# Kernel tuning notes

Hardware: AMD Instinct MI355X
Metric: run time of the kernel (lower is better)

## Reference

```python
"""Hybrid bidirectional diffusion / flow-matching backbone over latent tokens with a context prefix.

Inputs:
  x      (BATCH, SEQ, D_MODEL)      noisy latent tokens, flattened grid, row = t // GRID_W, col = t % GRID_W
  c      (BATCH, D_MODEL)           per-sample conditioning (timestep + pooled condition)
  ctx    (BATCH, CTX_LEN, D_MODEL)  context tokens (un-noised prefix, no positions)
  c_ctx  (D_MODEL,)                 learned modulation vector for context tokens
  plus per-layer parameters (stacked per mixer type).
Layer i uses mixer (i mod 3): 0 = Fourier token mixing, 1 = bidirectional mLSTM, 2 = grouped-query
attention with 2-D axial rotary positions. Each layer: RMSNorm -> adaLN shift/scale -> mixer branch
(gated by SiLU path) -> out projection -> adaLN-gated residual add. Output: final RMSNorm of the
latent stream, shape (BATCH, SEQ, D_MODEL).
"""
import functools
import jax, jax.numpy as jnp
from jax import lax

D_MODEL = 2048
BATCH = 16
SEQ = 2048
DEPTH = 4

GRID_W = 64
CTX_LEN = 256
N_MIXERS = 3
EPS = 1e-6

F_GROUPS = 4
M_HEADS = 8
M_DQK = D_MODEL // (2 * M_HEADS)
M_DV = D_MODEL // M_HEADS
M_QK = M_HEADS * M_DQK
M_V = M_HEADS * M_DV
M_CHUNK = 64
M_IN = 2 * M_QK + 3 * M_V + 4 * M_HEADS
A_HEADS = 16
A_KV = 4
A_HD = 128
A_GROUP = A_HEADS // A_KV
A_Q = A_HEADS * A_HD
A_KVW = A_KV * A_HD
A_IN = 2 * A_Q + 2 * A_KVW
A_BLOCK = 128
A_ROT_AXIS = A_HD // 2
ROPE_THETA = 10000.0

N_FNET = (DEPTH + 2) // 3
N_MLSTM = (DEPTH + 1) // 3
N_ATTN = DEPTH // 3


def _rmsnorm(x, g):
    x32 = x.astype(jnp.float32)
    y = x32 * lax.rsqrt(jnp.mean(x32 * x32, axis=-1, keepdims=True) + EPS)
    return (y * g.astype(jnp.float32)).astype(x.dtype)


def _fourier_mix(h):
    B, T, D = h.shape
    hg = h.astype(jnp.float32).reshape(B, T, F_GROUPS, D // F_GROUPS)
    y = jnp.fft.fft2(hg, axes=(1, 3), norm='ortho').real
    return y.reshape(B, T, D).astype(h.dtype)


def _fnet_branch(h, w_gate, w_out):
    return (_fourier_mix(h) * jax.nn.silu(h @ w_gate)) @ w_out


def _mlstm_chunk(carry, xs, emit):
    C, n, m = carry
    q, k, v, ig, lf = xs
    L = lf.shape[-1]
    b = jnp.cumsum(lf, axis=-1)
    b_end = b[..., -1]
    g = b_end[..., None] - b + ig
    m_new = jnp.maximum(b_end + m, jnp.max(g, axis=-1))
    w = jnp.exp(g - m_new[..., None])
    decay = jnp.exp(b_end + m - m_new)
    C_new = decay[..., None, None] * C + jnp.einsum('bhsd,bhse->bhde', k * w[..., None], v)
    n_new = decay[..., None] * n + jnp.einsum('bhs,bhsd->bhd', w, k)
    if not emit:
        return (C_new, n_new, m_new), None
    order = jnp.tril(jnp.ones((L, L), dtype=bool))
    dmat = jnp.where(order, b[..., :, None] - b[..., None, :] + ig[..., None, :], -jnp.inf)
    inter = b + m[..., None]
    m_t = jnp.maximum(inter, jnp.max(dmat, axis=-1))
    s = jnp.einsum('bhtd,bhsd->bhts', q, k) * jnp.exp(dmat - m_t[..., None])
    a = jnp.exp(inter - m_t)
    num = a[..., None] * jnp.einsum('bhtd,bhde->bhte', q, C) + jnp.einsum('bhts,bhse->bhte', s, v)
    den = a * jnp.einsum('bhtd,bhd->bht', q, n) + jnp.sum(s, axis=-1)
    h = num / jnp.maximum(jnp.abs(den), jnp.exp(-m_t))[..., None]
    return (C_new, n_new, m_new), h


def _mlstm_scan(q, k, v, ig, lf, state, emit):
    B, NH, T, _ = q.shape
    nc = T // M_CHUNK

    def to_chunks(a):
        a = a.reshape(a.shape[:2] + (nc, M_CHUNK) + a.shape[3:])
        return jnp.moveaxis(a, 2, 0)

    xs = (to_chunks(q), to_chunks(k), to_chunks(v), to_chunks(ig), to_chunks(lf))
    state, h = lax.scan(functools.partial(_mlstm_chunk, emit=emit), state, xs)
    if emit:
        h = jnp.moveaxis(h, 0, 2).reshape(B, NH, T, M_DV)
    return state, h


def _mlstm_bidir(q, k, v, ig_f, lf_f, ig_b, lf_b, st_f, st_b, emit):
    st_f, h_f = _mlstm_scan(q, k, v, ig_f, lf_f, st_f, emit)
    flip = lambda a: jnp.flip(a, axis=2)
    st_b, h_b = _mlstm_scan(flip(q), flip(k), flip(v), flip(ig_b), flip(lf_b), st_b, emit)
    h = (h_f + flip(h_b)) if emit else None
    return st_f, st_b, h


def _mlstm_branch(h_lat, h_ctx, w_in, b_gate, hn, w_out, ctx_out):
    f32 = jnp.float32
    idx = [M_QK, 2 * M_QK, 2 * M_QK + M_V, 2 * M_QK + 2 * M_V, 2 * M_QK + 2 * M_V + 4 * M_HEADS]

    def project(h):
        B, T, _ = h.shape
        q, k, v, o, g, z = jnp.split(h @ w_in, idx, axis=-1)
        heads = lambda a, d: a.reshape(B, T, M_HEADS, d).transpose(0, 2, 1, 3).astype(f32)
        q = heads(q, M_DQK) * (M_DQK ** -0.5)
        k = heads(k, M_DQK)
        v = heads(v, M_DV)
        g = (g.astype(f32) + b_gate.astype(f32)).reshape(B, T, 4, M_HEADS).transpose(2, 0, 3, 1)
        ig_f, fg_f, ig_b, fg_b = g[0], g[1], g[2], g[3]
        scan_in = (q, k, v, ig_f, jax.nn.log_sigmoid(fg_f), ig_b, jax.nn.log_sigmoid(fg_b))
        return scan_in, o, z

    def finish(h, o, z):
        B, _, T, _ = h.shape
        h = h.transpose(0, 2, 1, 3)
        y = jax.nn.sigmoid(o.astype(f32)).reshape(B, T, M_HEADS, M_DV) * h
        y = _rmsnorm(y, hn.reshape(M_HEADS, M_DV)).reshape(B, T, M_V).astype(z.dtype)
        return (y * jax.nn.silu(z)) @ w_out

    B = h_ctx.shape[0]
    zero = (jnp.zeros((B, M_HEADS, M_DQK, M_DV), f32), jnp.zeros((B, M_HEADS, M_DQK), f32),
            jnp.zeros((B, M_HEADS), f32))
    ctx_in, o_c, z_c = project(h_ctx)
    st_f, st_b, h_c = _mlstm_bidir(*ctx_in, zero, zero, emit=ctx_out)
    lat_in, o_x, z_x = project(h_lat)
    _, _, h_x = _mlstm_bidir(*lat_in, st_f, st_b, emit=True)
    y_lat = finish(h_x, o_x, z_x)
    y_ctx = finish(h_c, o_c, z_c) if ctx_out else None
    return y_lat, y_ctx


def _rope_tables(T):
    rows = T // GRID_W
    r = jnp.repeat(jnp.arange(rows), GRID_W).astype(jnp.float32)
    col = jnp.tile(jnp.arange(GRID_W), rows).astype(jnp.float32)
    freqs = ROPE_THETA ** (-jnp.arange(0, A_ROT_AXIS, 2, dtype=jnp.float32) / A_ROT_AXIS)
    ang = jnp.concatenate([r[:, None] * freqs, col[:, None] * freqs], axis=-1)
    return jnp.cos(ang), jnp.sin(ang)


def _rope(x, cos, sin):
    x32 = x.astype(jnp.float32).reshape(x.shape[:-1] + (A_HD // 2, 2))
    x0, x1 = x32[..., 0], x32[..., 1]
    c = cos[None, :, None, :]
    s = sin[None, :, None, :]
    out = jnp.stack([x0 * c - x1 * s, x0 * s + x1 * c], axis=-1).reshape(x.shape)
    return out.astype(x.dtype)


def _attend(q, k, v):
    B, Tq = q.shape[:2]
    nb = Tq // A_BLOCK
    qb = jnp.moveaxis(q.reshape((B, nb, A_BLOCK) + q.shape[2:]), 1, 0)

    def one(qblk):
        s = jnp.einsum('bqkgd,bskd->bkgqs', qblk, k).astype(jnp.float32) * (A_HD ** -0.5)
        p = jax.nn.softmax(s, axis=-1).astype(v.dtype)
        return jnp.einsum('bkgqs,bskd->bqkgd', p, v)

    o = lax.map(one, qb)
    return jnp.moveaxis(o, 0, 1).reshape(B, Tq, A_Q)


def _attn_branch(h_lat, h_ctx, w_in, qn, kn, w_out, ctx_out):
    def project(h):
        B, T, _ = h.shape
        q, k, v, z = jnp.split(h @ w_in, [A_Q, A_Q + A_KVW, A_Q + 2 * A_KVW], axis=-1)
        q = _rmsnorm(q.reshape(B, T, A_HEADS, A_HD), qn)
        k = _rmsnorm(k.reshape(B, T, A_KV, A_HD), kn)
        v = v.reshape(B, T, A_KV, A_HD)
        return q, k, v, z

    group = lambda q: q.reshape(q.shape[:2] + (A_KV, A_GROUP, A_HD))
    qc, kc, vc, zc = project(h_ctx)
    qx, kx, vx, zx = project(h_lat)
    cos, sin = _rope_tables(h_lat.shape[1])
    qx = _rope(qx, cos, sin)
    kx = _rope(kx, cos, sin)
    k_all = jnp.concatenate([kx, kc], axis=1)
    v_all = jnp.concatenate([vx, vc], axis=1)
    y_lat = (_attend(group(qx), k_all, v_all) * jax.nn.silu(zx)) @ w_out
    y_ctx = ((_attend(group(qc), kc, vc) * jax.nn.silu(zc)) @ w_out) if ctx_out else None
    return y_lat, y_ctx


def setup_inputs(seed: int = 0) -> dict:
    key = jax.random.key(seed)
    ks = jax.random.split(key, 20)
    D = D_MODEL
    nrm = lambda k, shape, s: jax.random.normal(k, shape, jnp.float32) * s
    f_bias = jnp.linspace(3.0, 6.0, M_HEADS, dtype=jnp.float32)
    base = jnp.stack([jnp.zeros_like(f_bias), f_bias, jnp.zeros_like(f_bias), f_bias])
    b_gate = (base[None] + nrm(ks[11], (N_MLSTM, 4, M_HEADS), 0.1)).reshape(N_MLSTM, 4 * M_HEADS)
    return {
        'x': nrm(ks[0], (BATCH, SEQ, D), 1.0),
        'c': nrm(ks[1], (BATCH, D), 1.0),
        'ctx': nrm(ks[2], (BATCH, CTX_LEN, D), 1.0),
        'c_ctx': nrm(ks[3], (D,), 1.0),
        'ada_w': nrm(ks[4], (DEPTH, D, 3 * D), 0.5 * D ** -0.5),
        'ada_b': nrm(ks[5], (DEPTH, 3 * D), 0.01),
        'norm_g': 1.0 + nrm(ks[6], (DEPTH, D), 0.02),
        'fnet_w_gate': nrm(ks[7], (N_FNET, D, D), D ** -0.5),
        'fnet_w_out': nrm(ks[8], (N_FNET, D, D), D ** -0.5),
        'mlstm_w_in': nrm(ks[9], (N_MLSTM, D, M_IN), D ** -0.5),
        'mlstm_b_gate': b_gate,
        'mlstm_hn': 1.0 + nrm(ks[12], (N_MLSTM, M_V), 0.02),
        'mlstm_w_out': nrm(ks[13], (N_MLSTM, M_V, D), M_V ** -0.5),
        'attn_w_in': nrm(ks[14], (N_ATTN, D, A_IN), D ** -0.5),
        'attn_qn': 1.0 + nrm(ks[15], (N_ATTN, A_HD), 0.02),
        'attn_kn': 1.0 + nrm(ks[16], (N_ATTN, A_HD), 0.02),
        'attn_w_out': nrm(ks[17], (N_ATTN, A_Q, D), A_Q ** -0.5),
        'final_g': 1.0 + nrm(ks[18], (D,), 0.02),
    }


def reference(x, c, ctx, c_ctx, ada_w, ada_b, norm_g, fnet_w_gate, fnet_w_out, mlstm_w_in,
              mlstm_b_gate, mlstm_hn, mlstm_w_out, attn_w_in, attn_qn, attn_kn, attn_w_out, final_g):
    sc = jax.nn.silu(c)
    sc_ctx = jax.nn.silu(c_ctx)
    for i in range(DEPTH):
        kind = i % N_MIXERS
        j = i // N_MIXERS
        ctx_out = i != DEPTH - 1
        shift, scale, gate = jnp.split(sc @ ada_w[i] + ada_b[i], 3, axis=-1)
        hx = _rmsnorm(x, norm_g[i]) * (1.0 + scale[:, None]) + shift[:, None]
        hc = None
        if ctx_out or kind != 0:
            shift_c, scale_c, gate_c = jnp.split(sc_ctx @ ada_w[i] + ada_b[i], 3, axis=-1)
            hc = _rmsnorm(ctx, norm_g[i]) * (1.0 + scale_c) + shift_c
        if kind == 0:
            y_x = _fnet_branch(hx, fnet_w_gate[j], fnet_w_out[j])
            y_c = _fnet_branch(hc, fnet_w_gate[j], fnet_w_out[j]) if ctx_out else None
        elif kind == 1:
            y_x, y_c = _mlstm_branch(hx, hc, mlstm_w_in[j], mlstm_b_gate[j], mlstm_hn[j],
                                     mlstm_w_out[j], ctx_out)
        else:
            y_x, y_c = _attn_branch(hx, hc, attn_w_in[j], attn_qn[j], attn_kn[j],
                                    attn_w_out[j], ctx_out)
        x = x + gate[:, None] * y_x
        if ctx_out:
            ctx = ctx + gate_c * y_c
    return _rmsnorm(x, final_g)
```

## Files before the change

kernel.hip:

```cpp
#include <hip/hip_runtime.h>
#include <hip/hip_cooperative_groups.h>
#include <cstdio>
#include <cstdint>
#include <type_traits>
namespace cg = cooperative_groups;

#define LAS __attribute__((address_space(3)))
#define DI __device__ __forceinline__
typedef unsigned short bf16_t;
typedef short bf16x8 __attribute__((ext_vector_type(8)));
typedef short s16x4 __attribute__((ext_vector_type(4)));
typedef float f32x2 __attribute__((ext_vector_type(2)));
typedef float f32x4 __attribute__((ext_vector_type(4)));
typedef float f32x16 __attribute__((ext_vector_type(16)));
typedef unsigned u32x2 __attribute__((ext_vector_type(2)));
typedef unsigned u32x4 __attribute__((ext_vector_type(4)));
typedef __bf16 bf16v2 __attribute__((ext_vector_type(2)));

constexpr int DM = 2048, NB = 16, TL = 2048, TC = 256, TB = TL + TC, NTOK = NB * TB;
constexpr int NWAVES = 8, NTHREADS = 512;
constexpr float EPS = 1e-6f;
constexpr int MOD_LD = 3 * DM;
constexpr int M_WA_ROWS = 6400, M_WB_ROWS = 3072;
constexpr size_t MiB = 1u << 20;
constexpr size_t WS_SCR_ = 301 * MiB;
constexpr size_t WS_MOD = 0;
constexpr size_t MOD_BYTES = (size_t)4 * 17 * MOD_LD * 4;
constexpr size_t WS_BAR = 1792 * 1024, ZERO_BYTES = 2 * MiB;
constexpr size_t WS_MODI = WS_SCR_ + 700 * MiB, MODI_BYTES = (size_t)4 * 17 * MOD_LD * 8;
constexpr float MODI_SCALE = 1073741824.f, MODI_INV = 9.313225746154785e-10f;
constexpr size_t WS_WFG = 2 * MiB, WS_WFO = 18 * MiB, WS_WMA = 34 * MiB, WS_WMB = 59 * MiB, WS_WMO = 71 * MiB, WS_WAI = 79 * MiB, WS_WAO = 99 * MiB;
constexpr size_t WS_DC = 107 * MiB, WS_DT = 108 * MiB, WS_DT2 = 124 * MiB, WS_CTXS = 125 * MiB, WS_H = 157 * MiB, WS_SCR = 301 * MiB;
constexpr size_t WS_END = 1024 * MiB;
constexpr size_t F_G = 0, F_PQX = 144 * MiB, F_PQC = 400 * MiB, F_A1 = 432 * MiB;
constexpr size_t M_Q = 0, M_K = 72 * MiB, M_KVT = 144 * MiB, M_G32 = 360 * MiB, M_HF = 365 * MiB, M_HB = 509 * MiB, M_SO = 0, M_SZ = 144 * MiB;
constexpr size_t A_Q = 0, A_K = 144 * MiB, A_V = 180 * MiB, A_SZ = 216 * MiB;
static_assert(WS_SCR + M_HB + 144 * MiB <= WS_END, "ws map");
constexpr int LDS_BYTES = 152576 + 1024;

DI unsigned pk2(float a, float b) { f32x2 v = {a, b}; return __builtin_bit_cast(unsigned, __builtin_convertvector(v, bf16v2)); }
DI float bf_lo(unsigned w) { return __uint_as_float(w << 16); }
DI float bf_hi(unsigned w) { return __uint_as_float(w & 0xffff0000u); }
DI float wave_sum(float v) {
#pragma unroll
    for (int o = 1; o < 64; o <<= 1) v += __shfl_xor(v, o);
    return v;
}
DI int otid(int wv) { int t; asm volatile("v_mbcnt_lo_u32_b32 %0, -1, 0\n\tv_mbcnt_hi_u32_b32 %0, -1, %0" : "=v"(t)); return wv * 64 + t; }
DI float siluf(float x) { return x * __builtin_amdgcn_rcpf(1.f + __expf(-x)); }
DI float sigmf(float x) { return __builtin_amdgcn_rcpf(1.f + __expf(-x)); }
DI void st_bf16x8(bf16_t* p, f32x4 a, f32x4 b) { u32x4 w = {pk2(a[0], a[1]), pk2(a[2], a[3]), pk2(b[0], b[1]), pk2(b[2], b[3])}; *(u32x4*)p = w; }
DI void ld_bf16x8(const bf16_t* p, f32x4& a, f32x4& b) { const u32x4 w = *(const u32x4*)p; a = (f32x4){bf_lo(w.x), bf_hi(w.x), bf_lo(w.y), bf_hi(w.y)}; b = (f32x4){bf_lo(w.z), bf_hi(w.z), bf_lo(w.w), bf_hi(w.w)}; }

DI f32x4 ldmod4(const long long* p) { return (f32x4){(float)p[0] * MODI_INV, (float)p[1] * MODI_INV, (float)p[2] * MODI_INV, (float)p[3] * MODI_INV}; }

struct Args { const float* in[18]; float* out; unsigned char* ws; int ph_lo, ph_hi; };

#define XB_TMO      128
#define XB_XCNT(j)  (256  + 64 * (j))
#define XB_XSUB(j)  (1280 + 64 * (j))
#define XB_XGEN(j)  (2304 + 64 * (j))
#define XB_TOP      3328
#define XB_TOPGEN   3392
#define XCD_BAR_WORDS 3456
#define XB_SPIN_CAP (1u << 18)

__device__ __forceinline__ unsigned xb_ld(unsigned* p)              { return __hip_atomic_load(p, __ATOMIC_RELAXED, __HIP_MEMORY_SCOPE_AGENT); }
__device__ __forceinline__ unsigned xb_add(unsigned* p, unsigned v) { return __hip_atomic_fetch_add(p, v, __ATOMIC_RELAXED, __HIP_MEMORY_SCOPE_AGENT); }
__device__ __forceinline__ unsigned xb_xcc_id() { return (unsigned)__builtin_amdgcn_s_getreg((3 << 11) | 20) & 0xFu; }
#define XB_SPIN(cond, bar) do { unsigned _sp = 0; while (cond) { __builtin_amdgcn_s_sleep(1); \
    if ((++_sp & 255u) == 0u) { if (xb_ld(&(bar)[XB_TMO])) break; if (_sp > XB_SPIN_CAP) { atomicAdd(&(bar)[XB_TMO], 1u); break; } } } } while (0)

struct XcdBarrier {
    unsigned* bar; unsigned x;
    volatile LAS unsigned* st;
};

__device__ __forceinline__ XcdBarrier xcd_barrier_post(unsigned* bar, volatile LAS unsigned* st, int wv) {
    XcdBarrier b; b.bar = bar; b.x = xb_xcc_id(); b.st = st;
    if (otid(wv) == 0) (void)xb_add(&bar[XB_XCNT(b.x)], 1u);
    return b;
}
__device__ __forceinline__ void xcd_barrier_complete(unsigned* bar, unsigned x, unsigned& nloc, unsigned& nx) {
    const unsigned G = gridDim.x * gridDim.y * gridDim.z;
    unsigned sum, cnt, mine, sp = 0u;
    for (;;) {
        sum = 0u; cnt = 0u; mine = 0u;
#pragma unroll
        for (unsigned j = 0; j < 16; ++j) { const unsigned c = xb_ld(&bar[XB_XCNT(j)]); sum += c; cnt += (c > 0u) ? 1u : 0u; mine = (j == x) ? c : mine; }
        if (sum == G) break;
        __builtin_amdgcn_s_sleep(1);
        if ((++sp & 255u) == 0u) { if (xb_ld(&bar[XB_TMO])) break; if (sp > XB_SPIN_CAP) { atomicAdd(&bar[XB_TMO], 1u); break; } }
    }
    nloc = mine > 0u ? mine : 1u; nx = cnt > 0u ? cnt : 1u;
}

__device__ __forceinline__ void xcd_barrier(const XcdBarrier& b, int wv) {
    asm volatile("s_waitcnt vmcnt(0)" ::: "memory");
    __syncthreads();
    if (otid(wv) == 0) {
        unsigned* bar = b.bar;
        __builtin_amdgcn_s_waitcnt(0);
        unsigned nloc = b.st[0], nx = b.st[1];
        if (nloc == 0u) { xcd_barrier_complete(bar, b.x, nloc, nx); b.st[0] = nloc; b.st[1] = nx; }
        const unsigned old = xb_add(&bar[XB_XSUB(b.x)], 1u);
        const unsigned gen = old / nloc;
        if (old + 1u == (gen + 1u) * nloc) {
            __builtin_amdgcn_fence(__ATOMIC_RELEASE, "agent");
            asm volatile("s_waitcnt vmcnt(0)" ::: "memory");
            const unsigned og = xb_add(&bar[XB_TOP], 1u);
            const unsigned tg = og / nx;
            if (og + 1u == (tg + 1u) * nx) xb_add(&bar[XB_TOPGEN], 1u);
            else XB_SPIN(xb_ld(&bar[XB_TOPGEN]) == tg, bar);
            __builtin_amdgcn_fence(__ATOMIC_ACQUIRE, "agent");
            xb_add(&bar[XB_XGEN(b.x)], 1u);
            asm volatile("s_waitcnt vmcnt(0)" ::: "memory");
        } else {
            XB_SPIN(xb_ld(&bar[XB_XGEN(b.x)]) == gen, bar);
            __builtin_amdgcn_fence(__ATOMIC_ACQUIRE, "agent");
            asm volatile("s_waitcnt vmcnt(0)" ::: "memory");
        }
    }
    __syncthreads();
}


namespace pg8 {
constexpr int BM = 256, BK = 64, HALF = 128, HTB = HALF * BK * 2, NXCD = 8;
DI int lds_byte(int r, int c) { const int st = (r >> 4) * 2 + (c >> 5), rr = r & 15, cc = c & 31, ob = rr * 64 + cc * 2; return st * 1024 + (ob ^ (((ob >> 9) & 1) << 5)); }
DI void stage_rc(int b, int& R, int& C) { const int st = b / 1024, sb = b % 1024, swz = sb ^ (((sb >> 9) & 1) << 5); R = (st >> 1) * 16 + swz / 64; C = (st & 1) * 32 + (swz % 64) / 2; }
DI int perm32(int rho) { const int n = rho >> 4, i = rho & 15; return 8 * (i >> 2) + 4 * n + (i & 3); }
// ... 237 lines not shown
                const float* xr = xrow_in(A, r);
#pragma unroll
                for (int j = 0; j < 4; ++j) { const f32x4* p = (const f32x4*)(xr + 512 * j + 8 * lane); v[k][j][0] = p[0]; v[k][j][1] = p[1]; }
            } else {
#pragma unroll
                for (int j = 0; j < 4; ++j) ld_bf16x8(XB + (size_t)r * DM + 512 * j + 8 * lane, v[k][j][0], v[k][j][1]);
            }
        }
#pragma unroll
        for (int k = 0; k < 2; ++k) {
            const int r = r0 + k; float ss = 0.f;
#pragma unroll
            for (int j = 0; j < 4; ++j)
#pragma unroll
                for (int q = 0; q < 4; ++q) ss += v[k][j][0][q] * v[k][j][0][q] + v[k][j][1][q] * v[k][j][1][q];
            const float rs = 1.0f / sqrtf(wave_sum(ss) * (1.f / DM) + EPS);
#pragma unroll
            for (int j = 0; j < 4; ++j) { const int c0 = 512 * j + 8 * lane; f32x4 o[2];
#pragma unroll
                for (int h = 0; h < 2; ++h) { const f32x4 g4 = *(const f32x4*)(ng + c0 + 4 * h), sh = *(const f32x4*)(mr + c0 + 4 * h), sc = *(const f32x4*)(mr + DM + c0 + 4 * h);
                    o[h] = (v[k][j][h] * rs) * g4 * (sc + 1.0f) + sh; }
                st_bf16x8(H + (size_t)r * DM + c0, o[0], o[1]); }
        }
    }
}
DI void final_norm_phase(const Args& A, const bf16_t* src, int wv) {
    const int tid = otid(wv), lane = tid & 63, wave = tid >> 6, G = gridDim.x;
    const float* fg = A.in[17];
    for (int r0 = (blockIdx.x * NWAVES + wave) * 2; r0 < NB * TL; r0 += G * NWAVES * 2) {
        f32x4 v[2][4][2];
#pragma unroll
        for (int k = 0; k < 2; ++k)
#pragma unroll
            for (int j = 0; j < 4; ++j) ld_bf16x8(src + (size_t)(r0 + k) * DM + 512 * j + 8 * lane, v[k][j][0], v[k][j][1]);
#pragma unroll
        for (int k = 0; k < 2; ++k) { float* orow = A.out + (size_t)(r0 + k) * DM; float ss = 0.f;
#pragma unroll
            for (int j = 0; j < 4; ++j)
#pragma unroll
                for (int q = 0; q < 4; ++q) ss += v[k][j][0][q] * v[k][j][0][q] + v[k][j][1][q] * v[k][j][1][q];
            const float rs = 1.0f / sqrtf(wave_sum(ss) * (1.f / DM) + EPS);
#pragma unroll
            for (int j = 0; j < 4; ++j) { const int c0 = 512 * j + 8 * lane;
#pragma unroll
                for (int h = 0; h < 2; ++h) { const f32x4 g4 = *(const f32x4*)(fg + c0 + 4 * h); *(f32x4*)(orow + c0 + 4 * h) = (v[k][j][h] * rs) * g4; } }
        }
    }
}

struct DescPlain {
    static constexpr bool RAW = false;
    const bf16_t* A; const bf16_t* B; int nN; bool latonly; int lda, ldb, K, total;
    DI void init(const bf16_t* A_, const bf16_t* B_, int nN_, bool lat) { A = A_; B = B_; nN = nN_; latonly = lat; lda = DM; ldb = DM; K = DM; total = (lat ? 128 : 144) * nN_; }
    DI pg8::Unit unit(int idx) const {
        const int nMt = latonly ? 128 : 144, nig = 8 * nN, gid = idx / nig, fm = gid * 8, gsz = (nMt - fm) < 8 ? (nMt - fm) : 8;
        const int pmi = fm + (idx % nig) % gsz, pn = (idx % nig) / gsz, pm = latonly ? (pmi / 8) * 9 + (pmi % 8) : pmi;
        pg8::Unit u; u.a = (const char*)(A + (size_t)pm * 256 * DM); u.b = (const char*)(B + (size_t)pn * 256 * DM); u.i0 = pm; u.i1 = pn; u.i2 = 0; return u;
    }
};
struct DescChan {
    static constexpr bool RAW = false;
    const bf16_t* DC; const bf16_t* H; int lda, ldb, K, total;
    DI void init(const bf16_t* DC_, const bf16_t* H_, bool lat) { DC = DC_; H = H_; lda = 512; ldb = DM; K = 512; total = lat ? 1024 : 1152; }
    DI pg8::Unit unit(int idx) const {
        pg8::Unit u; int b, g, mt, nt, toff;
        if (idx < 1024) { mt = idx % 2; nt = (idx / 2) % 8; g = (idx / 16) % 4; b = idx / 64; toff = nt * 256; u.i2 = nt; }
        else { const int j = idx - 1024; mt = j % 2; g = (j / 2) % 4; b = j / 8; toff = TL; u.i2 = 8; }
        u.a = (const char*)(DC + (size_t)mt * 256 * 512); u.b = (const char*)(H + ((size_t)b * TB + toff) * DM + g * 512); u.i0 = b * 4 + g; u.i1 = mt; return u;
    }
};
struct DescT {
    static constexpr bool RAW = false;
    const bf16_t* DT; const bf16_t* PQ; int nMt; int lda, ldb, K, total;
    DI void init(const bf16_t* DT_, const bf16_t* PQ_, int ld, int Kd, int coff, int nMt_) { DT = DT_ + coff; PQ = PQ_ + coff; nMt = nMt_; lda = ld; ldb = ld; K = Kd; total = NB * nMt_ * 8; }
    DI pg8::Unit unit(int idx) const {
        const int mt = idx % nMt, nt = (idx / nMt) % 8, b = idx / (nMt * 8);
        pg8::Unit u; u.a = (const char*)(DT + (size_t)mt * 256 * lda); u.b = (const char*)(PQ + ((size_t)b * DM + nt * 256) * ldb); u.i0 = b; u.i1 = mt; u.i2 = nt; return u;
    }
};

struct DescT2 {
    static constexpr bool RAW = true;
    const bf16_t* DT; const bf16_t* PQ; int lda, ldb, K, total;
    DI void init(const bf16_t* DT_, const bf16_t* PQ_) { DT = DT_; PQ = PQ_; lda = 4096; ldb = 4096; K = 2048; total = 2 * NB * 4 * 8; }
    DI bool valid(int L, int G) const { return ((L / G) >> 1) * G + (L % G) < NB * 4 * 8; }
    DI pg8::Unit unit(int L, int G) const {
        const int i = L / G, pair = (i >> 1) * G + (L % G), part = i & 1;
        const int mt = pair % 4, nt = (pair / 4) % 8, b = pair / 32, coff = part * 2048;
        pg8::Unit u; u.a = (const char*)(DT + (size_t)mt * 256 * 4096 + coff); u.b = (const char*)(PQ + ((size_t)b * DM + nt * 256) * 4096 + coff); u.i0 = b; u.i1 = mt; u.i2 = part * 8 + nt; return u;
    }
};

DI void resid_store(const Args& A, int layer, int pm, int row_l, int col, const float* modl, f32x4 v0, f32x4 v1) {
    const int b = pm / 9, tt = pm % 9;
    const float* gp = modl + (size_t)(tt < 8 ? b : 16) * MOD_LD + 2 * DM + col;
    const f32x4 g0 = *(const f32x4*)gp, g1 = *(const f32x4*)(gp + 4);
    bf16_t* XB = (bf16_t*)A.out;
    const size_t roff = ((size_t)pm * 256 + row_l) * DM + col;
    f32x4 x0, x1;
    if (layer == 0) {
        const float* src = (tt < 8) ? A.in[0] + ((size_t)b * TL + tt * 256 + row_l) * DM + col : A.in[2] + ((size_t)b * TC + row_l) * DM + col;
        x0 = *(const f32x4*)src; x1 = *(const f32x4*)(src + 4);
    } else ld_bf16x8(XB + roff, x0, x1);
    x0 = x0 + g0 * v0; x1 = x1 + g1 * v1;
    if (layer == 3) st_bf16x8((bf16_t*)(A.ws + WS_SCR + F_PQX) + ((size_t)b * TL + tt * 256 + row_l) * DM + col, x0, x1);
    else st_bf16x8(XB + roff, x0, x1);
}

struct EpiResid {
    static constexpr bool WHOLE_TILE = true;
    const float* x_in; const float* c_in; bf16_t* XB; bf16_t* X2; const float* modl; int layer;
    DI void init(const Args& A, int layer_) { x_in = A.in[0]; c_in = A.in[2]; XB = (bf16_t*)A.out; X2 = (bf16_t*)(A.ws + WS_SCR + F_PQX); modl = (const float*)(A.ws + WS_MOD) + (size_t)layer_ * 17 * MOD_LD; layer = layer_; }
    DI void run(const pg8::Unit& u, const f32x4 (&acc)[2][2][4][2], int wr, int wc, int fr, int fq) const {
        const int pm = u.i0, b = pm / 9, tt = pm % 9, col0 = u.i1 * 256 + wc * 32 + 8 * fq;
        f32x4 g[2][2];
#pragma unroll
        for (int bj = 0; bj < 2; ++bj) { const float* gp = modl + (size_t)(tt < 8 ? b : 16) * MOD_LD + 2 * DM + col0 + bj * 128; g[bj][0] = *(const f32x4*)gp; g[bj][1] = *(const f32x4*)(gp + 4); }
        if (layer != 0) {
            u32x4 xq[2][4][2];
#pragma unroll
            for (int ai = 0; ai < 2; ++ai)
#pragma unroll
                for (int m = 0; m < 4; ++m)
#pragma unroll
                    for (int bj = 0; bj < 2; ++bj) xq[ai][m][bj] = *(const u32x4*)(XB + ((size_t)pm * 256 + ai * 128 + wr * 64 + m * 16 + fr) * DM + col0 + bj * 128);
#pragma unroll
            for (int ai = 0; ai < 2; ++ai)
#pragma unroll
                for (int m = 0; m < 4; ++m)
#pragma unroll
                    for (int bj = 0; bj < 2; ++bj) {
                        const int row_l = ai * 128 + wr * 64 + m * 16 + fr; const u32x4 w = xq[ai][m][bj];
                        const f32x4 x0 = (f32x4){bf_lo(w.x), bf_hi(w.x), bf_lo(w.y), bf_hi(w.y)} + g[bj][0] * acc[ai][bj][m][0];
                        const f32x4 x1 = (f32x4){bf_lo(w.z), bf_hi(w.z), bf_lo(w.w), bf_hi(w.w)} + g[bj][1] * acc[ai][bj][m][1];
                        if (layer == 3) st_bf16x8(X2 + ((size_t)b * TL + tt * 256 + row_l) * DM + col0 + bj * 128, x0, x1);
                        else st_bf16x8(XB + ((size_t)pm * 256 + row_l) * DM + col0 + bj * 128, x0, x1);
                    }
        } else {
#pragma unroll
            for (int ai = 0; ai < 2; ++ai) {
                f32x4 xf[4][2][2];
#pragma unroll
                for (int m = 0; m < 4; ++m)
#pragma unroll
                    for (int bj = 0; bj < 2; ++bj) { const int row_l = ai * 128 + wr * 64 + m * 16 + fr;
                        const float* src = (tt < 8) ? x_in + ((size_t)b * TL + tt * 256 + row_l) * DM + col0 + bj * 128 : c_in + ((size_t)b * TC + row_l) * DM + col0 + bj * 128;
                        xf[m][bj][0] = *(const f32x4*)src; xf[m][bj][1] = *(const f32x4*)(src + 4); }
#pragma unroll
                for (int m = 0; m < 4; ++m)
#pragma unroll
                    for (int bj = 0; bj < 2; ++bj) { const int row_l = ai * 128 + wr * 64 + m * 16 + fr;
                        st_bf16x8(XB + ((size_t)pm * 256 + row_l) * DM + col0 + bj * 128, xf[m][bj][0] + g[bj][0] * acc[ai][bj][m][0], xf[m][bj][1] + g[bj][1] * acc[ai][bj][m][1]); }
            }
        }
    }
};

DI void fnet_layer(const Args& A, LAS unsigned char* lds, const XcdBarrier& gbar, int layer, int j, bool latonly, int wv) {
    unsigned char* ws = A.ws;
    const bf16_t* H = (const bf16_t*)(ws + WS_H); bf16_t* U = (bf16_t*)(ws + WS_H);
    bf16_t* Gt = (bf16_t*)(ws + WS_SCR + F_G); bf16_t* PQX = (bf16_t*)(ws + WS_SCR + F_PQX); bf16_t* PQC = (bf16_t*)(ws + WS_SCR + F_PQC);
    norm_phase(A, layer, latonly, wv);
    xcd_barrier(gbar, wv);
    {
        DescPlain D; D.init(H, (const bf16_t*)(ws + WS_WFG) + (size_t)j * DM * DM, 8, latonly);
        auto E = [=](const pg8::Unit& u, int row_l, int col_l, f32x4 v0, f32x4 v1) {
            f32x4 a, b;
#pragma unroll
            for (int q = 0; q < 4; ++q) { a[q] = siluf(v0[q]); b[q] = siluf(v1[q]); }
            st_bf16x8(Gt + ((size_t)u.i0 * 256 + row_l) * DM + u.i1 * 256 + col_l, a, b);
        };
        pg8::gemm_phase(lds, D, E, wv);
    }
    {
        DescChan D; D.init((const bf16_t*)(ws + WS_DC), H, latonly);
        auto E = [=](const pg8::Unit& u, int row_l, int col_l, f32x4 v0, f32x4 v1) {
            const int b = u.i0 >> 2, g = u.i0 & 3, m = row_l;
            bf16_t* base; size_t cs; int hs;
            if (u.i2 < 8) { base = PQX + ((size_t)b * DM + g * 512) * 4096 + u.i2 * 256 + col_l; cs = 4096; hs = 2048; }
            else          { base = PQC + ((size_t)b * DM + g * 512) * 512 + col_l; cs = 512; hs = 256; }
            const f32x4 z = {0.f, 0.f, 0.f, 0.f};
            if (u.i1 == 0) { st_bf16x8(base + (size_t)m * cs, v0, v1); if (m != 0) st_bf16x8(base + (size_t)(512 - m) * cs, v0, v1); }
            else if (m == 0) { st_bf16x8(base + (size_t)256 * cs, v0, v1); st_bf16x8(base + (size_t)256 * cs + hs, z, z); st_bf16x8(base + hs, z, z); }
            else { st_bf16x8(base + (size_t)m * cs + hs, v0, v1); st_bf16x8(base + (size_t)(512 - m) * cs + hs, z - v0, z - v1); }
        };
        pg8::gemm_phase(lds, D, E, wv);
    }
    xcd_barrier(gbar, wv);
    bf16_t* A1 = (bf16_t*)(ws + WS_SCR + F_A1);
    {
        const int tid = otid(wv), lane = tid & 63;
        for (int rr0 = (blockIdx.x * NWAVES + wv) * 4; rr0 < NB * DM; rr0 += gridDim.x * NWAVES * 4) {
            u32x4 raw[4][4];
#pragma unroll
            for (int k = 0; k < 4; ++k)
#pragma unroll
                for (int q = 0; q < 4; ++q) raw[k][q] = *(const u32x4*)(PQX + (size_t)(rr0 + k) * 4096 + (q * 64 + lane) * 8);
#pragma unroll
            for (int k = 0; k < 4; ++k) { float acc = 0.f;
#pragma unroll
                for (int q = 0; q < 4; ++q) { const u32x4 w = raw[k][q]; acc += (bf_lo(w.x) - bf_hi(w.x)) + (bf_lo(w.y) - bf_hi(w.y)) + (bf_lo(w.z) - bf_hi(w.z)) + (bf_lo(w.w) - bf_hi(w.w)); }
                acc = wave_sum(acc);
                if (lane == 0) { const int rr = rr0 + k; const size_t off = ((size_t)(rr >> 11) * TB + 1024) * DM + (rr & 2047);
                    U[off] = (bf16_t)(pk2(acc * 0.022097086912079608f * __uint_as_float((unsigned)Gt[off] << 16), 0.f) & 0xffffu); } }
        }
    }
    {
        DescT2 D; D.init((const bf16_t*)(ws + WS_DT), PQX);
        auto E = [=](const pg8::Unit& u, int row_l, int col_l, f32x4 v0, f32x4 v1) {
            const int k = u.i1 * 256 + row_l, col = (u.i2 & 7) * 256 + col_l;
            bf16_t* ap = A1 + ((size_t)u.i0 * 1024 + k) * DM + col;
            if (u.i2 < 8) { st_bf16x8(ap, v0, v1); return; }
            f32x4 a0, a1; ld_bf16x8(ap, a0, a1);
            const size_t off = ((size_t)u.i0 * TB + k) * DM + col;
            f32x4 g0, g1; ld_bf16x8(Gt + off, g0, g1);
            st_bf16x8(U + off, (a0 + v0) * g0, (a1 + v1) * g1);
            if (k != 0) { const size_t off2 = ((size_t)u.i0 * TB + (TL - k)) * DM + col; ld_bf16x8(Gt + off2, g0, g1); st_bf16x8(U + off2, (a0 - v0) * g0, (a1 - v1) * g1); }
        };
        pg8::gemm_phase(lds, D, E, wv);
    }
    if (!latonly) {
        DescT D; D.init((const bf16_t*)(ws + WS_DT2), PQC, 512, 512, 0, 1);
        auto E = [=](const pg8::Unit& u, int row_l, int col_l, f32x4 v0, f32x4 v1) {
            const size_t off = ((size_t)u.i0 * TB + TL + row_l) * DM + u.i2 * 256 + col_l;
            f32x4 g0, g1; ld_bf16x8(Gt + off, g0, g1);
            st_bf16x8(U + off, v0 * g0, v1 * g1);
        };
        pg8::gemm_phase(lds, D, E, wv);
    }
    xcd_barrier(gbar, wv);
    {
        DescPlain D; D.init(U, (const bf16_t*)(ws + WS_WFO) + (size_t)j * DM * DM, 8, latonly);
        EpiResid E; E.init(A, layer);
        pg8::gemm_phase(lds, D, E, wv);
    }
    xcd_barrier(gbar, wv);
}


namespace att {
constexpr int D = 128, NW = 8, QBLK = 32, KVBLK = 64;
constexpr float SCALE = 0.088388347648318440f;
constexpr float THR = 8.f;
constexpr int LDQ = 2048, LDK = 512;
constexpr size_t SHM_V = KVBLK * D * 2, SHM_K = KVBLK * D * 2;
typedef float f32x8 __attribute__((ext_vector_type(8)));
#define KSWZ(row, colB) ((row) * 256 + ((colB) ^ (((row) & 7) << 4)))
#define SBAR() __builtin_amdgcn_sched_barrier(0)
DI int crow(int r, int hi) { return (r & 3) + 8 * (r >> 2) + 4 * hi; }
DI unsigned cvtpk(float lo, float hi) { unsigned r; asm volatile("v_cvt_pk_bf16_f32 %0, %1, %2" : "=v"(r) : "v"(lo), "v"(hi)); return r; }
DI void partialSM(f32x16& p0, f32x16& p1, float& m_reg, float& mn, float& alpha) {
  constexpr float C = SCALE * 1.4426950408889634f;
  float pmax = p0[0];
#pragma unroll
  for (int r = 1; r < 16; ++r) pmax = fmaxf(pmax, p0[r]);
#pragma unroll
  for (int r = 0; r < 16; ++r) pmax = fmaxf(pmax, p1[r]);
  { auto rr = __builtin_amdgcn_permlane32_swap(__float_as_uint(pmax), __float_as_uint(pmax), false, false);
    pmax = fmaxf(__uint_as_float(rr[0]), __uint_as_float(rr[1])); }
  if (__builtin_expect(__all(pmax - m_reg <= THR / SCALE), 1)) { mn = m_reg; alpha = 1.f; }
  else { mn = fmaxf(m_reg, pmax); alpha = __builtin_amdgcn_exp2f((m_reg - mn) * C); m_reg = mn; }
  float mnC = -mn * C;
#pragma unroll
  for (int r = 0; r < 16; ++r) p0[r] = fmaf(p0[r], C, mnC);
#pragma unroll
  for (int r = 0; r < 16; ++r) p1[r] = fmaf(p1[r], C, mnC);
#pragma unroll
  for (int r = 0; r < 16; ++r) p0[r] = __builtin_amdgcn_exp2f(p0[r]);
}
DI void finishSM(f32x16& p0, f32x16& p1, float alpha, float& l_reg, bf16x8& pa0, bf16x8& pa1, bf16x8& pa2, bf16x8& pa3) {
#pragma unroll
  for (int r = 0; r < 16; ++r) p1[r] = __builtin_amdgcn_exp2f(p1[r]);
  float ps = 0;
#pragma unroll
  for (int r = 0; r < 16; ++r) ps += p0[r];
#pragma unroll
  for (int r = 0; r < 16; ++r) ps += p1[r];
  { auto rr = __builtin_amdgcn_permlane32_swap(__float_as_uint(ps), __float_as_uint(ps), false, false);
    ps = __uint_as_float(rr[0]) + __uint_as_float(rr[1]); }
  l_reg = l_reg * alpha + ps;
#define PK4(P, BASE, OUT) do { unsigned a0 = cvtpk(P[BASE + 0], P[BASE + 1]), a1 = cvtpk(P[BASE + 2], P[BASE + 3]);   \
    unsigned b0 = cvtpk(P[BASE + 4], P[BASE + 5]), b1 = cvtpk(P[BASE + 6], P[BASE + 7]);                              \
    auto r0 = __builtin_amdgcn_permlane32_swap(a0, b0, false, false); auto r1 = __builtin_amdgcn_permlane32_swap(a1, b1, false, false); \
    u32x4 w = {r0[0], r1[0], r0[1], r1[1]}; OUT = *reinterpret_cast<bf16x8*>(&w); } while (0)
  PK4(p0, 0, pa0); PK4(p0, 8, pa1); PK4(p1, 0, pa2); PK4(p1, 8, pa3);
#undef PK4
}
DI void qkt(f32x16& p0, f32x16& p1, const bf16_t* Ks, const bf16x8* qr, int r32, int hi) {
  p0 = f32x16{}; p1 = f32x16{};
#pragma unroll
  for (int d0 = 0; d0 < 8; ++d0) { int cb = (d0 * 16 + hi * 8) * 2;
    bf16x8 b0 = *reinterpret_cast<const bf16x8*>((const char*)Ks + KSWZ(r32, cb));
    bf16x8 b1 = *reinterpret_cast<const bf16x8*>((const char*)Ks + KSWZ(32 + r32, cb));
    p0 = __builtin_amdgcn_mfma_f32_32x32x16_bf16(b0, qr[d0], p0, 0, 0, 0);
    p1 = __builtin_amdgcn_mfma_f32_32x32x16_bf16(b1, qr[d0], p1, 0, 0, 0); }
}
DI int v_st(int k, int c) { const int kk = (k & ~0xC) | ((k & 4) << 1) | ((k & 8) >> 1); return ((kk >> 3) * 4 + (c >> 5)) * 512 + ((kk & 7) * 32 + (c & 31)) * 2; }
DI int v_rd_base(int lane) { return ((lane & 3) << 3) | (((lane >> 2) & 3) << 6) | (((lane >> 4) & 1) << 5) | (((lane >> 5) & 1) << 8); }
constexpr int v_rd_off(int d0, int ks, int half) { return d0 * 512 + ks * 4096 + half * 2048; }
template <int OFF> DI s16x4 tr_read(int vb) {
// ... 548 lines not shown
```

Measured before the change: 6.520 ms.

## Exploit real-input FFT conjugate symmetry to halve the Fourier GEMM tiles

The DFT GEMM over feature columns now computes only every other 256-column tile. The mirrored columns are reconstructed in the epilogue through the real-signal conjugate symmetry, writing reversed-index outputs from the sum/difference terms. A separate dot-product pass using v_dot2c bf16 instructions handles the Nyquist/self-mirror column (offset 256 within each 512 group). This trades roughly half of the matrix work for scattered, unaligned narrow stores in the epilogue and an extra vector reduction pass. An unused residual helper is also removed.

New measurement: 6.429 ms. No clear change (-1.4%).

```diff
diff --git a/kernel.hip b/kernel.hip
--- a/kernel.hip
+++ b/kernel.hip
@@ -47,6 +47,7 @@
     return v;
 }
 DI int otid(int wv) { int t; asm volatile("v_mbcnt_lo_u32_b32 %0, -1, 0\n\tv_mbcnt_hi_u32_b32 %0, -1, %0" : "=v"(t)); return wv * 64 + t; }
+DI float dot2g(unsigned a, unsigned b, float c) { asm("v_dot2c_f32_bf16 %0, %1, %2" : "+v"(c) : "v"(a), "v"(b)); return c; }
 DI float siluf(float x) { return x * __builtin_amdgcn_rcpf(1.f + __expf(-x)); }
 DI float sigmf(float x) { return __builtin_amdgcn_rcpf(1.f + __expf(-x)); }
 DI void st_bf16x8(bf16_t* p, f32x4 a, f32x4 b) { u32x4 w = {pk2(a[0], a[1]), pk2(a[2], a[3]), pk2(b[0], b[1]), pk2(b[2], b[3])}; *(u32x4*)p = w; }
@@ -450,30 +451,14 @@
 struct DescT2 {
     static constexpr bool RAW = true;
     const bf16_t* DT; const bf16_t* PQ; int lda, ldb, K, total;
-    DI void init(const bf16_t* DT_, const bf16_t* PQ_) { DT = DT_; PQ = PQ_; lda = 4096; ldb = 4096; K = 2048; total = 2 * NB * 4 * 8; }
-    DI bool valid(int L, int G) const { return ((L / G) >> 1) * G + (L % G) < NB * 4 * 8; }
+    DI void init(const bf16_t* DT_, const bf16_t* PQ_) { DT = DT_; PQ = PQ_; lda = 4096; ldb = 4096; K = 2048; total = 2 * NB * 4 * 4; }
+    DI bool valid(int L, int G) const { return ((L / G) >> 1) * G + (L % G) < NB * 4 * 4; }
     DI pg8::Unit unit(int L, int G) const {
         const int i = L / G, pair = (i >> 1) * G + (L % G), part = i & 1;
-        const int mt = pair % 4, nt = (pair / 4) % 8, b = pair / 32, coff = part * 2048;
+        const int mt = pair % 4, nt = 2 * ((pair / 4) % 4), b = pair / 16, coff = part * 2048;
         pg8::Unit u; u.a = (const char*)(DT + (size_t)mt * 256 * 4096 + coff); u.b = (const char*)(PQ + ((size_t)b * DM + nt * 256) * 4096 + coff); u.i0 = b; u.i1 = mt; u.i2 = part * 8 + nt; return u;
     }
 };
-
-DI void resid_store(const Args& A, int layer, int pm, int row_l, int col, const float* modl, f32x4 v0, f32x4 v1) {
-    const int b = pm / 9, tt = pm % 9;
-    const float* gp = modl + (size_t)(tt < 8 ? b : 16) * MOD_LD + 2 * DM + col;
-    const f32x4 g0 = *(const f32x4*)gp, g1 = *(const f32x4*)(gp + 4);
-    bf16_t* XB = (bf16_t*)A.out;
-    const size_t roff = ((size_t)pm * 256 + row_l) * DM + col;
-    f32x4 x0, x1;
-    if (layer == 0) {
-        const float* src = (tt < 8) ? A.in[0] + ((size_t)b * TL + tt * 256 + row_l) * DM + col : A.in[2] + ((size_t)b * TC + row_l) * DM + col;
-        x0 = *(const f32x4*)src; x1 = *(const f32x4*)(src + 4);
-    } else ld_bf16x8(XB + roff, x0, x1);
-    x0 = x0 + g0 * v0; x1 = x1 + g1 * v1;
-    if (layer == 3) st_bf16x8((bf16_t*)(A.ws + WS_SCR + F_PQX) + ((size_t)b * TL + tt * 256 + row_l) * DM + col, x0, x1);
-    else st_bf16x8(XB + roff, x0, x1);
-}
 
 struct EpiResid {
     static constexpr bool WHOLE_TILE = true;
@@ -574,6 +559,35 @@
         }
     }
     {
+        const int tid = otid(wv), lane = tid & 63; const bf16_t* DTm = (const bf16_t*)(ws + WS_DT);
+        for (int it = blockIdx.x * NWAVES + wv; it < 64 * 256; it += gridDim.x * NWAVES) {
+            const int bg = it >> 8, kq = it & 255, b = bg >> 2, ch = (bg & 3) * 512 + 256;
+            const bf16_t* pr = PQX + ((size_t)b * DM + ch) * 4096;
+            u32x4 pv[4], dv[4][4];
+#pragma unroll
+            for (int q = 0; q < 4; ++q) pv[q] = *(const u32x4*)(pr + (q * 64 + lane) * 8);
+#pragma unroll
+            for (int kk = 0; kk < 4; ++kk)
+#pragma unroll
+                for (int q = 0; q < 4; ++q) dv[kk][q] = *(const u32x4*)(DTm + (size_t)(kq * 4 + kk) * 4096 + (q * 64 + lane) * 8);
+            float accs[4];
+#pragma unroll
+            for (int kk = 0; kk < 4; ++kk) { float acc = 0.f;
+#pragma unroll
+                for (int q = 0; q < 4; ++q) { acc = dot2g(dv[kk][q].x, pv[q].x, acc); acc = dot2g(dv[kk][q].y, pv[q].y, acc); acc = dot2g(dv[kk][q].z, pv[q].z, acc); acc = dot2g(dv[kk][q].w, pv[q].w, acc); }
+                accs[kk] = wave_sum(acc); }
+            if (lane == 0) {
+                unsigned short g1[4], g2[4];
+#pragma unroll
+                for (int kk = 0; kk < 4; ++kk) { const int k = kq * 4 + kk; g1[kk] = Gt[((size_t)b * TB + k) * DM + ch]; g2[kk] = Gt[((size_t)b * TB + ((TL - k) & (TL - 1))) * DM + ch]; }
+#pragma unroll
+                for (int kk = 0; kk < 4; ++kk) { const int k = kq * 4 + kk;
+                    U[((size_t)b * TB + k) * DM + ch] = (bf16_t)(pk2(accs[kk] * __uint_as_float((unsigned)g1[kk] << 16), 0.f) & 0xffffu);
+                    if (k != 0) U[((size_t)b * TB + (TL - k)) * DM + ch] = (bf16_t)(pk2(accs[kk] * __uint_as_float((unsigned)g2[kk] << 16), 0.f) & 0xffffu); }
+            }
+        }
+    }
+    {
         DescT2 D; D.init((const bf16_t*)(ws + WS_DT), PQX);
         auto E = [=](const pg8::Unit& u, int row_l, int col_l, f32x4 v0, f32x4 v1) {
             const int k = u.i1 * 256 + row_l, col = (u.i2 & 7) * 256 + col_l;
@@ -584,6 +598,25 @@
             f32x4 g0, g1; ld_bf16x8(Gt + off, g0, g1);
             st_bf16x8(U + off, (a0 + v0) * g0, (a1 + v1) * g1);
             if (k != 0) { const size_t off2 = ((size_t)u.i0 * TB + (TL - k)) * DM + col; ld_bf16x8(Gt + off2, g0, g1); st_bf16x8(U + off2, (a0 - v0) * g0, (a1 - v1) * g1); }
+            const f32x4 s0 = a0 + v0, s1 = a1 + v1, d0 = a0 - v0, d1 = a1 - v1;
+            const float sm[8] = {s0[0], s0[1], s0[2], s0[3], s1[0], s1[1], s1[2], s1[3]}, df[8] = {d0[0], d0[1], d0[2], d0[3], d1[0], d1[1], d1[2], d1[3]};
+            const size_t rowk = ((size_t)u.i0 * TB + k) * DM, rowT = ((size_t)u.i0 * TB + (TL - k)) * DM; const int cm = (col & ~255) + 512 - col_l;
+            {
+                const bf16_t* gk_ = Gt + rowk + cm - 8; const bf16_t* gT_ = Gt + rowT + cm - 8; bf16_t* uk_ = U + rowk + cm - 8; bf16_t* uT_ = U + rowT + cm - 8;
+                const unsigned short ka1 = gk_[1]; const unsigned ka2 = *(const unsigned*)(gk_ + 2); const u32x2 ka4 = *(const u32x2*)(gk_ + 4); const unsigned short ka0 = col_l ? gk_[8] : (unsigned short)0;
+                unsigned short ta1 = 0, ta0 = 0; unsigned ta2 = 0; u32x2 ta4 = {0u, 0u};
+                if (k != 0) { ta1 = gT_[1]; ta2 = *(const unsigned*)(gT_ + 2); ta4 = *(const u32x2*)(gT_ + 4); ta0 = col_l ? gT_[8] : (unsigned short)0; }
+                uk_[1] = (bf16_t)(pk2(df[7] * __uint_as_float((unsigned)ka1 << 16), 0.f) & 0xffffu);
+                *(unsigned*)(uk_ + 2) = pk2(df[6] * bf_lo(ka2), df[5] * bf_hi(ka2));
+                *(u32x2*)(uk_ + 4) = (u32x2){pk2(df[4] * bf_lo(ka4.x), df[3] * bf_hi(ka4.x)), pk2(df[2] * bf_lo(ka4.y), df[1] * bf_hi(ka4.y))};
+                if (col_l) uk_[8] = (bf16_t)(pk2(df[0] * __uint_as_float((unsigned)ka0 << 16), 0.f) & 0xffffu);
+                if (k != 0) {
+                    uT_[1] = (bf16_t)(pk2(sm[7] * __uint_as_float((unsigned)ta1 << 16), 0.f) & 0xffffu);
+                    *(unsigned*)(uT_ + 2) = pk2(sm[6] * bf_lo(ta2), sm[5] * bf_hi(ta2));
+                    *(u32x2*)(uT_ + 4) = (u32x2){pk2(sm[4] * bf_lo(ta4.x), sm[3] * bf_hi(ta4.x)), pk2(sm[2] * bf_lo(ta4.y), sm[1] * bf_hi(ta4.y))};
+                    if (col_l) uT_[8] = (bf16_t)(pk2(sm[0] * __uint_as_float((unsigned)ta0 << 16), 0.f) & 0xffffu);
+                }
+            }
         };
         pg8::gemm_phase(lds, D, E, wv);
     }
```
